# Kernel optimization log

Measured on AMD Instinct MI355X. Metric: run time of the kernel, lower is better.

## Reference

```python
import jax, jax.numpy as jnp
from jax import lax
import numpy as np

D_MODEL = 1024
BATCH = 32
SEQ = 2048
DEPTH = 1
DEC_BATCH = 16
DEC_SEQ = 16
PAST_LEN = 4096

CHUNK = 64
HEAD_DIM = 64
H_A = 8
H_B = 8
W_A = H_A * HEAD_DIM
W_B = H_B * HEAD_DIM
BAND_CHUNKS = 8
BAND_PAST = BAND_CHUNKS * CHUNK
BAND_LEN = BAND_PAST + CHUNK
MAX_REL = 128
Q_BLOCK = 128
PLE_DIM = 256
PEER_HEADS = 8
PEER_DK = 128
N_KEYS = 128
N_EXPERTS = N_KEYS * N_KEYS
PEER_TOPK = 16
PEER_TOKEN_BLOCK = 256
RMS_EPS = 1e-6
FORGET_BIAS_INIT = 3.0
IN_W = 3 * W_A + H_A + 3 * W_B + 2 * D_MODEL
IN_SPLITS = [int(s) for s in np.cumsum([W_A, W_A, W_A, H_A, W_B, W_B, W_B, D_MODEL])]


def rms_norm(x, g):
    xf = x.astype(jnp.float32)
    y = xf * lax.rsqrt(jnp.mean(xf * xf, axis=-1, keepdims=True) + RMS_EPS)
    return (y * g.astype(jnp.float32)).astype(x.dtype)


def mixer_projections(h, g_mix, w_in, b_f, qn_a, kn_a, qn_b, kn_b):
    B, T, _ = h.shape
    n1 = rms_norm(h, g_mix)
    z = n1 @ w_in
    qa, ka, va, fl, qb, kb, vb, ga, gb = jnp.split(z, IN_SPLITS, axis=-1)
    qa = rms_norm(qa.reshape(B, T, H_A, HEAD_DIM), qn_a)
    ka = rms_norm(ka.reshape(B, T, H_A, HEAD_DIM), kn_a)
    va = va.reshape(B, T, H_A, HEAD_DIM)
    qb = rms_norm(qb.reshape(B, T, H_B, HEAD_DIM), qn_b)
    kb = rms_norm(kb.reshape(B, T, H_B, HEAD_DIM), kn_b)
    vb = vb.reshape(B, T, H_B, HEAD_DIM)
    log_f = jax.nn.log_sigmoid(fl.astype(jnp.float32) + b_f.astype(jnp.float32))
    return qa, ka, va, log_f, qb, kb, vb, jax.nn.sigmoid(ga), jax.nn.sigmoid(gb)


def forgetting_attention_prompt(q, k, v, log_f):
    B, T, H, Dh = q.shape
    c = jnp.cumsum(log_f, axis=1)
    cT = c.transpose(0, 2, 1)
    nb = T // Q_BLOCK
    qb = q.reshape(B, nb, Q_BLOCK, H, Dh).transpose(1, 0, 2, 3, 4)
    cb = cT.reshape(B, H, nb, Q_BLOCK).transpose(2, 0, 1, 3)
    kpos = jnp.arange(T)
    scale = HEAD_DIM ** -0.5

    def block(args):
        i, qi, ci = args
        s = jnp.einsum('bqhd,bkhd->bhqk', qi, k).astype(jnp.float32) * scale
        s = s + ci[..., None] - cT[:, :, None, :]
        qpos = i * Q_BLOCK + jnp.arange(Q_BLOCK)
        s = jnp.where(kpos[None, :] <= qpos[:, None], s, -jnp.inf)
        p = jax.nn.softmax(s, axis=-1).astype(v.dtype)
        return jnp.einsum('bhqk,bkhd->bqhd', p, v)

    out = lax.map(block, (jnp.arange(nb), qb, cb))
    return out.transpose(1, 0, 2, 3, 4).reshape(B, T, H * Dh)


def forgetting_attention_sample(q, k_new, v_new, logf_new, k_cache, v_cache, logf_cache):
    B, n, H, Dh = q.shape
    P = k_cache.shape[1]
    k = jnp.concatenate([k_cache.astype(k_new.dtype), k_new], axis=1)
    v = jnp.concatenate([v_cache.astype(v_new.dtype), v_new], axis=1)
    c = jnp.cumsum(jnp.concatenate([logf_cache.astype(jnp.float32), logf_new], axis=1), axis=1)
    cT = c.transpose(0, 2, 1)
    s = jnp.einsum('bqhd,bkhd->bhqk', q, k).astype(jnp.float32) * (HEAD_DIM ** -0.5)
    s = s + cT[:, :, P:, None] - cT[:, :, None, :]
    mask = jnp.arange(P + n)[None, :] <= (P + jnp.arange(n))[:, None]
    s = jnp.where(mask, s, -jnp.inf)
    p = jax.nn.softmax(s, axis=-1).astype(v.dtype)
    return jnp.einsum('bhqk,bkhd->bqhd', p, v).reshape(B, n, H * Dh)


def rel_bias_lookup(rel_bias, rel):
    idx = jnp.clip(rel, -MAX_REL, MAX_REL) + MAX_REL
    return rel_bias[:, idx].astype(jnp.float32)


def chunk_band_prompt(q, k, v, rel_bias):
    B, T, H, Dh = q.shape
    nc = T // CHUNK
    kp = jnp.pad(k, ((0, 0), (BAND_PAST, 0), (0, 0), (0, 0)))
    vp = jnp.pad(v, ((0, 0), (BAND_PAST, 0), (0, 0), (0, 0)))
    qc = q.reshape(B, nc, CHUNK, H, Dh).transpose(1, 0, 2, 3, 4)
    i = jnp.arange(CHUNK)
    j = jnp.arange(BAND_LEN)
    bias = rel_bias_lookup(rel_bias, (j[None, :] - BAND_PAST) - i[:, None])
    scale = HEAD_DIM ** -0.5

    def chunk(args):
        c, qi = args
        kb = lax.dynamic_slice_in_dim(kp, c * CHUNK, BAND_LEN, axis=1)
        vb = lax.dynamic_slice_in_dim(vp, c * CHUNK, BAND_LEN, axis=1)
        s = jnp.einsum('bqhd,bkhd->bhqk', qi, kb).astype(jnp.float32) * scale + bias
        s = jnp.where(j >= BAND_PAST - c * CHUNK, s, -jnp.inf)
        p = jax.nn.softmax(s, axis=-1).astype(vb.dtype)
        return jnp.einsum('bhqk,bkhd->bqhd', p, vb)

    out = lax.map(chunk, (jnp.arange(nc), qc))
    return out.transpose(1, 0, 2, 3, 4).reshape(B, T, H * Dh)


def chunk_band_sample(q, k_new, v_new, k_cache, v_cache, rel_bias):
    B, n, H, Dh = q.shape
    L = k_cache.shape[1]
    k = jnp.concatenate([k_cache.astype(k_new.dtype), k_new], axis=1)
    v = jnp.concatenate([v_cache.astype(v_new.dtype), v_new], axis=1)
    i = jnp.arange(n)
    j = jnp.arange(L + n)
    bias = rel_bias_lookup(rel_bias, (j[None, :] - L) - i[:, None])
    s = jnp.einsum('bqhd,bkhd->bhqk', q, k).astype(jnp.float32) * (HEAD_DIM ** -0.5) + bias
    p = jax.nn.softmax(s, axis=-1).astype(v.dtype)
    return jnp.einsum('bhqk,bkhd->bqhd', p, v).reshape(B, n, H * Dh)


def peer_ffn(x, w_q, sub_keys, u, v):
    T, D = x.shape
    pad = (-T) % PEER_TOKEN_BLOCK
    xb = jnp.pad(x, ((0, pad), (0, 0))).reshape(-1, PEER_TOKEN_BLOCK, D)

    def block(xi):
        t = xi.shape[0]
        q = (xi @ w_q).reshape(t, PEER_HEADS, 2, PEER_DK // 2)
        s = jnp.einsum('thpc,hpnc->thpn', q, sub_keys).astype(jnp.float32)
        top_s, top_i = lax.top_k(s, PEER_TOPK)
        cand_s = (top_s[:, :, 0, :, None] + top_s[:, :, 1, None, :]).reshape(t, PEER_HEADS, PEER_TOPK * PEER_TOPK)
        cand_i = (top_i[:, :, 0, :, None] * N_KEYS + top_i[:, :, 1, None, :]).reshape(t, PEER_HEADS, PEER_TOPK * PEER_TOPK)
        best_s, pos = lax.top_k(cand_s, PEER_TOPK)
        idx = jnp.take_along_axis(cand_i, pos, axis=-1)
        g = jax.nn.softmax(best_s, axis=-1)
        hid = jax.nn.gelu(jnp.einsum('thkd,td->thk', u[idx], xi).astype(jnp.float32))
        wgt = (g * hid).astype(xi.dtype)
        return jnp.einsum('thk,thkd->td', wgt, v[idx])

    return lax.map(block, xb).reshape(-1, D)[:T]


def merge_and_channel(h, ya, yb, ga, gb, p_l, w_up_a, w_up_b, w_out, g_ffn, peer_wq, peer_subkeys,
                      peer_u, peer_v, g_ple, w_ple_gate, w_ple_proj):
    merged = ga * (ya @ w_up_a) + gb * (yb @ w_up_b)
    h = h + merged @ w_out
    B, T, D = h.shape
    n2 = rms_norm(h, g_ffn)
    h = h + peer_ffn(n2.reshape(B * T, D), peer_wq, peer_subkeys, peer_u, peer_v).reshape(B, T, D)
    gate = jax.nn.sigmoid(rms_norm(h, g_ple) @ w_ple_gate)
    return h + gate * (p_l @ w_ple_proj)


def setup_inputs(seed: int = 0) -> dict:
    key = jax.random.key(seed)
    ks = jax.random.split(key, 28)
    nrm = lambda k, shape, s=1.0: jax.random.normal(k, shape, jnp.float32) * s
    lb = min(BAND_PAST, PAST_LEN)
    return {
        "x_prompt": nrm(ks[0], (BATCH, SEQ, D_MODEL)),
        "x_sample": nrm(ks[1], (DEC_BATCH, DEC_SEQ, D_MODEL)),
        "cache_a_k": nrm(ks[2], (DEPTH, DEC_BATCH, PAST_LEN, H_A, HEAD_DIM)),
        "cache_a_v": nrm(ks[3], (DEPTH, DEC_BATCH, PAST_LEN, H_A, HEAD_DIM)),
        "cache_a_logf": jax.nn.log_sigmoid(nrm(ks[4], (DEPTH, DEC_BATCH, PAST_LEN, H_A)) + FORGET_BIAS_INIT),
        "cache_b_k": nrm(ks[5], (DEPTH, DEC_BATCH, lb, H_B, HEAD_DIM)),
        "cache_b_v": nrm(ks[6], (DEPTH, DEC_BATCH, lb, H_B, HEAD_DIM)),
        "p_prompt": nrm(ks[7], (DEPTH, BATCH, SEQ, PLE_DIM)),
        "p_sample": nrm(ks[8], (DEPTH, DEC_BATCH, DEC_SEQ, PLE_DIM)),
        "g_mix": 1.0 + nrm(ks[9], (DEPTH, D_MODEL), 0.02),
        "w_in": nrm(ks[10], (DEPTH, D_MODEL, IN_W), D_MODEL ** -0.5),
        "b_f": FORGET_BIAS_INIT + nrm(ks[11], (DEPTH, H_A), 0.1),
        "qn_a": 1.0 + nrm(ks[12], (DEPTH, HEAD_DIM), 0.02),
        "kn_a": 1.0 + nrm(ks[13], (DEPTH, HEAD_DIM), 0.02),
        "qn_b": 1.0 + nrm(ks[14], (DEPTH, HEAD_DIM), 0.02),
        "kn_b": 1.0 + nrm(ks[15], (DEPTH, HEAD_DIM), 0.02),
        "rel_bias_b": nrm(ks[16], (DEPTH, H_B, 2 * MAX_REL + 1), 0.1),
        "w_up_a": nrm(ks[17], (DEPTH, W_A, D_MODEL), W_A ** -0.5),
        "w_up_b": nrm(ks[18], (DEPTH, W_B, D_MODEL), W_B ** -0.5),
        "w_out": nrm(ks[19], (DEPTH, D_MODEL, D_MODEL), D_MODEL ** -0.5),
        "g_ffn": 1.0 + nrm(ks[20], (DEPTH, D_MODEL), 0.02),
        "peer_wq": nrm(ks[21], (DEPTH, D_MODEL, PEER_HEADS * PEER_DK), D_MODEL ** -0.5),
        "peer_subkeys": nrm(ks[22], (DEPTH, PEER_HEADS, 2, N_KEYS, PEER_DK // 2), (PEER_DK // 2) ** -0.5),
        "peer_u": nrm(ks[23], (DEPTH, N_EXPERTS, D_MODEL), D_MODEL ** -0.5),
        "peer_v": nrm(ks[24], (DEPTH, N_EXPERTS, D_MODEL), 0.25),
        "g_ple": 1.0 + nrm(ks[25], (DEPTH, D_MODEL), 0.02),
        "w_ple_gate": nrm(ks[26], (DEPTH, D_MODEL, D_MODEL), D_MODEL ** -0.5),
        "w_ple_proj": nrm(ks[27], (DEPTH, PLE_DIM, D_MODEL), PLE_DIM ** -0.5),
    }


def reference(x_prompt, x_sample, cache_a_k, cache_a_v, cache_a_logf, cache_b_k, cache_b_v, p_prompt, p_sample,
              g_mix, w_in, b_f, qn_a, kn_a, qn_b, kn_b, rel_bias_b, w_up_a, w_up_b, w_out, g_ffn,
              peer_wq, peer_subkeys, peer_u, peer_v, g_ple, w_ple_gate, w_ple_proj):
    hp, hs = x_prompt, x_sample
    akp, avp, afp, bkp, bvp = [], [], [], [], []
    aks, avs, afs, bks, bvs = [], [], [], [], []
    for l in range(DEPTH):
        proj = (g_mix[l], w_in[l], b_f[l], qn_a[l], kn_a[l], qn_b[l], kn_b[l])
        chan = (w_up_a[l], w_up_b[l], w_out[l], g_ffn[l], peer_wq[l], peer_subkeys[l], peer_u[l], peer_v[l],
                g_ple[l], w_ple_gate[l], w_ple_proj[l])
        qa, ka, va, lf, qb, kb, vb, ga, gb = mixer_projections(hp, *proj)
        ya = forgetting_attention_prompt(qa, ka, va, lf)
        yb = chunk_band_prompt(qb, kb, vb, rel_bias_b[l])
        hp = merge_and_channel(hp, ya, yb, ga, gb, p_prompt[l], *chan)
        akp.append(ka); avp.append(va); afp.append(lf)
        bkp.append(kb[:, -BAND_PAST:]); bvp.append(vb[:, -BAND_PAST:])
        qa, ka, va, lf, qb, kb, vb, ga, gb = mixer_projections(hs, *proj)
        ya = forgetting_attention_sample(qa, ka, va, lf, cache_a_k[l], cache_a_v[l], cache_a_logf[l])
        yb = chunk_band_sample(qb, kb, vb, cache_b_k[l], cache_b_v[l], rel_bias_b[l])
        hs = merge_and_channel(hs, ya, yb, ga, gb, p_sample[l], *chan)
        aks.append(ka); avs.append(va); afs.append(lf); bks.append(kb); bvs.append(vb)
    return (hp, hs,
            jnp.stack(akp), jnp.stack(avp), jnp.stack(afp), jnp.stack(bkp), jnp.stack(bvp),
# ... rest of the reference not shown
```

## Files before the change

kernel.hip:

```cpp
#include <hip/hip_runtime.h>
#include <hip/hip_cooperative_groups.h>
#include <cstdio>
namespace cg = cooperative_groups;

typedef unsigned short u16;
typedef unsigned int u32;
typedef short bf16x8 __attribute__((ext_vector_type(8)));
typedef short s16x4 __attribute__((ext_vector_type(4)));
typedef float f32x4 __attribute__((ext_vector_type(4)));
typedef unsigned int u32x4 __attribute__((ext_vector_type(4)));
typedef unsigned int u32x2 __attribute__((ext_vector_type(2)));
typedef __bf16 bf16x2_t __attribute__((ext_vector_type(2)));

#define DI __device__ __forceinline__
#define LAUNDER(x) asm volatile("" : "+v"(x))

constexpr int TP = 65536, TS = 256, TT = TP + TS;
constexpr float LOG2E = 1.4426950408889634f;
constexpr float EPS = 1e-6f;
constexpr float U_SCALE = 1024.f, V_SCALE = 128.f;

constexpr size_t O_AK_P = 67371008, O_AV_P = 100925440, O_AF_P = 134479872, O_BK_P = 135004160,
                 O_BV_P = 143392768, O_AK_S = 151781376, O_AV_S = 151912448, O_AF_S = 152043520,
                 O_BK_S = 152045568, O_BV_S = 152176640;

constexpr size_t SZ_ACT = (size_t)TT * 1024 * 2;
constexpr size_t SZ_HALF = (size_t)TT * 512 * 2;
constexpr size_t W_XB = 0;
constexpr size_t W_QKV = SZ_ACT;
constexpr size_t W_GA = W_QKV + 6 * SZ_HALF;
constexpr size_t W_GB = W_GA + SZ_ACT;
constexpr size_t W_PB = W_GB + SZ_ACT;
constexpr size_t W_WIN = W_PB + (size_t)TT * 256 * 2;
constexpr size_t W_WUPA = W_WIN + (size_t)5120 * 1024 * 2;
constexpr size_t W_WUPB = W_WUPA + 1024 * 512 * 2;
constexpr size_t W_WOUT = W_WUPB + 1024 * 512 * 2;
constexpr size_t W_WQ = W_WOUT + 1024 * 1024 * 2;
constexpr size_t W_WG = W_WQ + 1024 * 1024 * 2;
constexpr size_t W_WPP = W_WG + 1024 * 1024 * 2;
constexpr size_t W_UB = W_WPP + 1024 * 256 * 2;
constexpr size_t W_VB = W_UB + (size_t)16384 * 1024 * 2;
constexpr size_t W_SK = W_VB + (size_t)16384 * 1024 * 2;
constexpr size_t W_RS1 = W_SK + 131072 * 2;
constexpr size_t W_SSQ2 = W_RS1 + (size_t)TT * 4;
constexpr size_t W_RS3 = W_SSQ2 + (size_t)TT * 64;
constexpr size_t W_CUMP = W_RS3 + (size_t)TT * 4;
constexpr size_t W_CUMS = W_CUMP + (size_t)256 * 2048 * 4;
constexpr size_t W_SSQ3 = W_CUMS + (size_t)128 * 4112 * 4 + 1024;
constexpr size_t W_END = W_SSQ3 + (size_t)TT * 8 * 4;
constexpr size_t W_IDX = W_GA;
constexpr size_t W_G = W_GA + (size_t)32 * 1024 * 1024;
constexpr size_t SZ_PH = (size_t)TT * 128 * 4;


struct Params {
  const float *x_p, *x_s, *cak, *cav, *caf, *cbk, *cbv, *p_p, *p_s, *g_mix, *w_in, *b_f, *qn_a, *kn_a,
      *qn_b, *kn_b, *relb, *w_up_a, *w_up_b, *w_out, *g_ffn, *peer_wq, *peer_sk, *peer_u, *peer_v, *g_ple,
      *w_gate, *w_proj;
  float* out;
  char* ws;
};

constexpr int SMEM_BYTES = 128 * 129 * 4 + 2 * 64 * 17 * 4 + 256;

DI float* ph_slice(char* ws, int x) { return (float*)(ws + (x < 4 ? W_XB + (size_t)x * SZ_PH : W_GB + (size_t)(x - 4) * SZ_PH)); }
DI u16 f2bf(float x) { return __builtin_bit_cast(u16, (__bf16)x); }
DI float bf2f(u16 h) { return __uint_as_float(((u32)h) << 16); }
DI u32 pack2(float a, float b) { bf16x2_t v = {(__bf16)a, (__bf16)b}; return __builtin_bit_cast(u32, v); }
DI float wave_sum(float v) {
#pragma unroll
  for (int o = 32; o; o >>= 1) v += __shfl_xor(v, o);
  return v;
}
DI f32x4 mfma16(bf16x8 a, bf16x8 b, f32x4 c) { return __builtin_amdgcn_mfma_f32_16x16x32_bf16(a, b, c, 0, 0, 0); }
DI float sigmoidf_(float x) { return 1.f / (1.f + __expf(-x)); }
DI u32 mono(float x) { u32 u = __float_as_uint(x); u32 m = (u32)((int)u >> 31) | 0x80000000u; return u ^ m; }
DI float unmono(u32 k) { u32 m = ((k >> 31) - 1u) | 0x80000000u; return __uint_as_float(k ^ m); }
DI void insert16(u32 (&L)[16], u32 x) {
#pragma unroll
  for (int s = 0; s < 16; s++) { u32 mx = max(L[s], x); x = min(L[s], x); L[s] = mx; }
}
DI float gelu_tanh(float x) {
  float u = 0.7978845608028654f * (x + 0.044715f * x * x * x);
  float t = 1.f - 2.f / (1.f + __expf(2.f * u));
  return 0.5f * x * (1.f + t);
}

constexpr int GSTR = 72;
constexpr int GBUF = 2 * 128 * GSTR;
constexpr int RS_OFF = 2 * GBUF * 2;
DI void gemm_compute(const u16* As, const u16* Bs, f32x4 (&acc)[4][4], int wm, int wn, int r, int quad) {
#pragma unroll
  for (int ks = 0; ks < 2; ks++) {
    bf16x8 af[4], bfr[4];
#pragma unroll
    for (int mi = 0; mi < 4; mi++) af[mi] = *(const bf16x8*)(As + (wm * 64 + mi * 16 + r) * GSTR + ks * 32 + quad * 8);
#pragma unroll
    for (int ni = 0; ni < 4; ni++) bfr[ni] = *(const bf16x8*)(Bs + (wn * 64 + ni * 16 + r) * GSTR + ks * 32 + quad * 8);
#pragma unroll
    for (int mi = 0; mi < 4; mi++)
#pragma unroll
      for (int ni = 0; ni < 4; ni++) acc[mi][ni] = mfma16(af[mi], bfr[ni], acc[mi][ni]);
    if (ks == 0) __builtin_amdgcn_sched_barrier(0);
  }
}
DI void gemm_mainloop(const u16* __restrict__ A, int lda, const u16* __restrict__ B, int ldb, int K, u16* smem,
                      f32x4 (&acc)[4][4]) {
  const int tid = threadIdx.x, lane = tid & 63, w = tid >> 6, wm = w >> 1, wn = w & 1, r = lane & 15, quad = lane >> 4;
  u16* As0 = smem;
  u16* Bs0 = smem + 128 * GSTR;
  u16* As1 = smem + GBUF;
  u16* Bs1 = As1 + 128 * GSTR;
  u32x4 r0a[4], r0b[4], r1a[4], r1b[4];
  const int lrow = tid >> 3, lch = tid & 7;
  const u16* ap = A + (size_t)lrow * lda + lch * 8;
  const u16* bp = B + (size_t)lrow * ldb + lch * 8;
  const int lo = lrow * GSTR + lch * 8;
  const int nk = K >> 6, km = nk - 1;
// ... 272 lines not shown
      }
      {
        float v = lane < 16 ? P.out[O_AF_S + (size_t)(b * 16 + lane) * 8 + h] : 0.f;
#pragma unroll
        for (int o = 1; o < 64; o <<= 1) { float n = __shfl_up(v, o); if (lane >= o) v += n; }
        v += carry;
        if (lane < 16) CUMS[(size_t)rr * 4112 + 4096 + lane] = v * LOG2E;
      }
    }
  }
}

DI void phase1_tile(const Params& P, int mt, int nt, char* smem) {
  const int tid = threadIdx.x, lane = tid & 63, w = tid >> 6, wm = w >> 1, wn = w & 1, r = lane & 15, quad = lane >> 4;
  const int m0 = mt * 128, n0 = nt * 128;
  char* ws = P.ws;
  f32x4 acc[4][4];
  zero_acc(acc);
  gemm_mainloop((const u16*)(ws + W_XB) + (size_t)m0 * 1024, 1024, (const u16*)(ws + W_WIN) + (size_t)n0 * 1024, 1024, 1024,
                (u16*)smem, acc);
  float* Cs = (float*)smem;
  stage_acc(acc, Cs);
  const bool sample = m0 >= TP;
  const int c4 = tid & 31, rsub = tid >> 5;
  const float* RS1 = (const float*)(ws + W_RS1) + m0;
  if (n0 < 3072) {
    const int seg = n0 >> 9, hc = n0 & 511;
    const bool normed = (seg != 2 && seg != 5);
    const float* gain = seg == 0 ? P.qn_a : seg == 1 ? P.kn_a : seg == 3 ? P.qn_b : P.kn_b;
    const float qs = (seg == 0 || seg == 3) ? 0.125f * LOG2E : 1.f;
    f32x4 gn = (f32x4){1.f, 1.f, 1.f, 1.f};
    if (normed) gn = *(const f32x4*)(gain + (c4 & 15) * 4) * qs;
    u16* dp = (u16*)(ws + W_QKV + (size_t)seg * SZ_HALF) + (size_t)m0 * 512 + hc + c4 * 4;
    float* op = nullptr;
    if (seg == 1 || seg == 2) {
      op = sample ? P.out + (seg == 1 ? O_AK_S : O_AV_S) + (size_t)(m0 - TP) * 512 : P.out + (seg == 1 ? O_AK_P : O_AV_P) + (size_t)m0 * 512;
    } else if (seg == 4 || seg == 5) {
      if (sample) op = P.out + (seg == 4 ? O_BK_S : O_BV_S) + (size_t)(m0 - TP) * 512;
      else if ((m0 & 2047) >= 1536) op = P.out + (seg == 4 ? O_BK_P : O_BV_P) + ((size_t)(m0 >> 11) * 512 + ((m0 & 2047) - 1536)) * 512;
    }
    if (op) op += hc + c4 * 4;
#pragma unroll 4
    for (int p = 0; p < 16; p++) {
      const int row = p * 8 + rsub;
      f32x4 v = *(const f32x4*)(Cs + row * CSTR + c4 * 4) * RS1[row];
      if (normed) {
        float ss = v.x * v.x + v.y * v.y + v.z * v.z + v.w * v.w;
        ss += __shfl_xor(ss, 1);
        ss += __shfl_xor(ss, 2);
        ss += __shfl_xor(ss, 4);
        ss += __shfl_xor(ss, 8);
        v = v * gn * rsqrtf(ss * (1.f / 64.f) + EPS);
      }
      *(u32x2*)(dp + (size_t)row * 512) = pack4(v);
      if (op) *(f32x4*)(op + (size_t)row * 512) = v;
    }
  } else {
    u16* dp = (n0 < 4096 ? (u16*)(ws + W_GA) + (n0 - 3072) : (u16*)(ws + W_GB) + (n0 - 4096)) + (size_t)m0 * 1024 + c4 * 4;
#pragma unroll 4
    for (int p = 0; p < 16; p++) {
      const int row = p * 8 + rsub;
      f32x4 v = *(const f32x4*)(Cs + row * CSTR + c4 * 4) * RS1[row];
      v = (f32x4){sigmoidf_(v.x), sigmoidf_(v.y), sigmoidf_(v.z), sigmoidf_(v.w)};
      *(u32x2*)(dp + (size_t)row * 1024) = pack4(v);
    }
  }
}

constexpr int ASTR = 72;
constexpr int ASTAGE = 2 * 64 * ASTR * 2 + 256;
constexpr int TAB_OFF = 2 * ASTAGE;
struct AttnState { f32x4 o[4]; float m, l; };

DI s16x4 tr_read(const u16* p) {
  return __builtin_amdgcn_ds_read_tr16_b64_v4i16((__attribute__((address_space(3))) s16x4*)(p));
}

template <int MODE>
DI void attn_step(const u16* Ks, const u16* Vs, const bf16x8 (&qf)[2], AttnState& st, int kpos0, int qpos, int qlim,
                  float cq, const float* cum, const float* tab, bool domask) {
  const int lane = threadIdx.x & 63, r = lane & 15, quad = lane >> 4;
  const bool farband = (MODE == 1) && (kpos0 + 31 - (qpos - r) <= -128);
  f32x4 s[2];
#pragma unroll
  for (int t = 0; t < 2; t++) {
    f32x4 a4 = (f32x4){0.f, 0.f, 0.f, 0.f};
#pragma unroll
    for (int ks = 0; ks < 2; ks++) {
      bf16x8 kf = *(const bf16x8*)(Ks + (t * 16 + r) * ASTR + ks * 32 + quad * 8);
      a4 = mfma16(kf, qf[ks], a4);
    }
    s[t] = a4;
  }
#pragma unroll
  for (int t = 0; t < 2; t++) {
    const int kb = kpos0 + t * 16 + quad * 4;
    if (MODE == 0) {
      f32x4 c4 = *(const f32x4*)(cum + kb);
#pragma unroll
      for (int j = 0; j < 4; j++) s[t][j] += cq - c4[j];
    } else if (farband) {
      const float b0 = tab[0];
#pragma unroll
      for (int j = 0; j < 4; j++) s[t][j] += b0;
    } else {
#pragma unroll
      for (int j = 0; j < 4; j++) {
        int rel = kb + j - qpos;
        rel = min(max(rel, -128), 128) + 128;
        s[t][j] += tab[rel];
      }
    }
    if (domask) {
#pragma unroll
      for (int j = 0; j < 4; j++)
        if (kb + j > qlim) s[t][j] = -1e30f;
    }
// ... 245 lines not shown
  char* ws = P.ws;
  const u16* YA = (const u16*)(ws + W_XB);
  const u16* YB = YA + (size_t)TT * 512;
  const u16* GA = (const u16*)(ws + W_GA);
  const u16* GB = (const u16*)(ws + W_GB);
  u16* MRG = (u16*)(ws + W_QKV);
  f32x4 acc[4][4];
  zero_acc(acc);
  gemm_mainloop(YA + (size_t)m0 * 512, 512, (const u16*)(ws + W_WUPA) + (size_t)n0 * 512, 512, 512, (u16*)smem, acc);
  float* Cs = (float*)smem;
  const int c4 = tid & 31, rsub = tid >> 5;
  const size_t tofs = (size_t)m0 * 1024 + n0 + c4 * 4;
  stage_acc(acc, Cs);
#pragma unroll 4
  for (int p = 0; p < 16; p++) {
    const int row = p * 8 + rsub;
    const f32x4 v = *(const f32x4*)(Cs + row * CSTR + c4 * 4);
    const f32x4 gv = unpack4(*(const u32x2*)(GA + tofs + (size_t)row * 1024));
    *(u32x2*)(MRG + tofs + (size_t)row * 1024) = pack4(v * gv);
  }
  zero_acc(acc);
  gemm_mainloop(YB + (size_t)m0 * 512, 512, (const u16*)(ws + W_WUPB) + (size_t)n0 * 512, 512, 512, (u16*)smem, acc);
  stage_acc(acc, Cs);
#pragma unroll 4
  for (int p = 0; p < 16; p++) {
    const int row = p * 8 + rsub;
    const f32x4 v = *(const f32x4*)(Cs + row * CSTR + c4 * 4);
    const f32x4 gv = unpack4(*(const u32x2*)(GB + tofs + (size_t)row * 1024));
    const f32x4 m1 = unpack4(*(const u32x2*)(MRG + tofs + (size_t)row * 1024));
    *(u32x2*)(MRG + tofs + (size_t)row * 1024) = pack4(m1 + v * gv);
  }
}

DI void phase4_tile(const Params& P, int mt, int nt, char* smem) {
  const int tid = threadIdx.x, lane = tid & 63, w = tid >> 6, wm = w >> 1, wn = w & 1, r = lane & 15, quad = lane >> 4;
  const int m0 = mt * 128, n0 = nt * 128;
  char* ws = P.ws;
  const u16* MRG = (const u16*)(ws + W_QKV);
  u16* H1B = (u16*)(ws + W_QKV + SZ_ACT);
  float* SSQ2 = (float*)(ws + W_SSQ2);
  f32x4 acc[4][4];
  zero_acc(acc);
  gemm_mainloop(MRG + (size_t)m0 * 1024, 1024, (const u16*)(ws + W_WOUT) + (size_t)n0 * 1024, 1024, 1024, (u16*)smem, acc);
  const float* xb = m0 < TP ? P.x_p : P.x_s - (size_t)TP * 1024;
  float* Cs = (float*)smem;
  const int c4 = tid & 31, rsub = tid >> 5;
  const size_t tofs = (size_t)m0 * 1024 + n0 + c4 * 4;
  stage_acc(acc, Cs);
#pragma unroll 4
  for (int p = 0; p < 16; p++) {
    const int row = p * 8 + rsub;
    const f32x4 v = *(const f32x4*)(Cs + row * CSTR + c4 * 4);
    const f32x4 h1 = *(const f32x4*)(xb + tofs + (size_t)row * 1024) + v;
    *(f32x4*)(P.out + tofs + (size_t)row * 1024) = h1;
    *(u32x2*)(H1B + tofs + (size_t)row * 1024) = pack4(h1);
    float ss = h1.x * h1.x + h1.y * h1.y + h1.z * h1.z + h1.w * h1.w;
    ss += __shfl_xor(ss, 1);
    ss += __shfl_xor(ss, 2);
    ss += __shfl_xor(ss, 4);
    ss += __shfl_xor(ss, 8);
    ss += __shfl_xor(ss, 16);
    if (c4 == 0) SSQ2[(size_t)(m0 + row) * 16 + nt] = ss;
  }
}

DI void phase5_tile(const Params& P, int mt, int nt, char* smem) {
  const int tid = threadIdx.x, lane = tid & 63, w = tid >> 6, wm = w >> 1, wn = w & 1, r = lane & 15, quad = lane >> 4;
  const int m0 = mt * 128, n0 = nt * 128;
  char* ws = P.ws;
  const u16* H1B = (const u16*)(ws + W_QKV + SZ_ACT);
  u16* QP = (u16*)(ws + W_QKV + 2 * SZ_ACT);
  const float* SSQ2 = (const float*)(ws + W_SSQ2);
  float* rs_s = (float*)(smem + RS_OFF);
  __syncthreads();
  if (tid < 128) {
    float s = 0.f;
#pragma unroll
    for (int i = 0; i < 8; i++) s += SSQ2[(size_t)(m0 + tid) * 16 + i];
    rs_s[tid] = rsqrtf(s * (1.f / 1024.f) + EPS);
  }
  f32x4 acc[4][4];
  zero_acc(acc);
  gemm_mainloop(H1B + (size_t)m0 * 1024, 1024, (const u16*)(ws + W_WQ) + (size_t)n0 * 1024, 1024, 1024, (u16*)smem, acc);
  float* Cs = (float*)smem;
  const int c4 = tid & 31, rsub = tid >> 5;
  const size_t tofs = (size_t)m0 * 1024 + n0 + c4 * 4;
  stage_acc(acc, Cs);
#pragma unroll 4
  for (int p = 0; p < 16; p++) {
    const int row = p * 8 + rsub;
    const f32x4 v = *(const f32x4*)(Cs + row * CSTR + c4 * 4) * rs_s[row];
    *(u32x2*)(QP + tofs + (size_t)row * 1024) = pack4(v);
  }
}

DI void bitonic_merge16(u32 (&L)[16]) {
#pragma unroll
  for (int st = 8; st >= 1; st >>= 1)
#pragma unroll
    for (int i = 0; i < 16; i++)
      if ((i & st) == 0) { u32 hi = max(L[i], L[i + st]); u32 lo = min(L[i], L[i + st]); L[i] = hi; L[i + st] = lo; }
}
DI void bitonic_sort16(u32 (&L)[16]) {
#pragma unroll
  for (int k = 2; k <= 16; k <<= 1)
#pragma unroll
    for (int j = k >> 1; j > 0; j >>= 1)
// ... 123 lines not shown
        const u32 sl = m & 63u;
        const int i = tabi[sl], j = tabj[sl];
        const u32 au = lists[tid * 17 + i], bu = lists[(64 + tid) * 17 + j];
        val[s] = unmono(au & ~127u) + unmono(bu & ~127u);
        idx[s] = (au & 127u) * 128u + (bu & 127u);
        mx = fmaxf(mx, val[s]);
      }
      float sum = 0.f;
#pragma unroll
      for (int s = 0; s < 16; s++) { val[s] = __expf(val[s] - mx); sum += val[s]; }
      const float inv = 1.f / sum;
      const size_t so = ((size_t)(tok0 + tid) * 8 + h) * 16;
      {
        u32* ib = (u32*)(IDXo + (size_t)(tok0 + tid) * 128 + h * 2);
#pragma unroll
        for (int gg = 0; gg < 8; gg++) ib[gg * 8] = idx[gg] | (idx[gg + 8] << 16);
      }
#pragma unroll
      for (int s = 0; s < 4; s++)
        *(f32x4*)(Go + so + s * 4) = (f32x4){val[s * 4] * inv, val[s * 4 + 1] * inv, val[s * 4 + 2] * inv, val[s * 4 + 3] * inv};
    }
    __syncthreads();
  }
}

typedef float f32x2 __attribute__((ext_vector_type(2)));
DI float dot4_fp8(u32 w, float x0, float x1, float x2, float x3, float acc) {
  f32x2 lo = __builtin_amdgcn_cvt_pk_f32_fp8((int)w, false);
  f32x2 hi = __builtin_amdgcn_cvt_pk_f32_fp8((int)w, true);
  acc = fmaf(lo[0], x0, acc);
  acc = fmaf(lo[1], x1, acc);
  acc = fmaf(hi[0], x2, acc);
  acc = fmaf(hi[1], x3, acc);
  return acc;
}
DI void axpy4_fp8(u32 w, float wgt, float& o0, float& o1, float& o2, float& o3) {
  f32x2 lo = __builtin_amdgcn_cvt_pk_f32_fp8((int)w, false);
  f32x2 hi = __builtin_amdgcn_cvt_pk_f32_fp8((int)w, true);
  o0 = fmaf(wgt, lo[0], o0);
  o1 = fmaf(wgt, lo[1], o1);
  o2 = fmaf(wgt, hi[0], o2);
  o3 = fmaf(wgt, hi[1], o3);
}

struct RowSet { u32x4 r[16]; };
DI void gather_rows(RowSet& R, const unsigned char* base, u32 lofs, u32x4 ea, u32x4 eb) {
  const u32 ev[8] = {ea.x, ea.y, ea.z, ea.w, eb.x, eb.y, eb.z, eb.w};
#pragma unroll
  for (int i = 0; i < 8; i++) {
    R.r[2 * i] = *(const u32x4*)(base + (((ev[i] & 0xffffu) << 7) + lofs));
    R.r[2 * i + 1] = *(const u32x4*)(base + (((ev[i] >> 16) << 7) + lofs));
  }
}
DI void b1_compute(const RowSet& R, u32x4 xa, u32x4 xb, float* pr, int c, bool valid) {
  float xf[16];
  xf[0] = __uint_as_float(xa.x << 16); xf[1] = __uint_as_float(xa.x & 0xffff0000u);
  xf[2] = __uint_as_float(xa.y << 16); xf[3] = __uint_as_float(xa.y & 0xffff0000u);
  xf[4] = __uint_as_float(xa.z << 16); xf[5] = __uint_as_float(xa.z & 0xffff0000u);
  xf[6] = __uint_as_float(xa.w << 16); xf[7] = __uint_as_float(xa.w & 0xffff0000u);
  xf[8] = __uint_as_float(xb.x << 16); xf[9] = __uint_as_float(xb.x & 0xffff0000u);
  xf[10] = __uint_as_float(xb.y << 16); xf[11] = __uint_as_float(xb.y & 0xffff0000u);
  xf[12] = __uint_as_float(xb.z << 16); xf[13] = __uint_as_float(xb.z & 0xffff0000u);
  xf[14] = __uint_as_float(xb.w << 16); xf[15] = __uint_as_float(xb.w & 0xffff0000u);
  float p[16];
#pragma unroll
  for (int i = 0; i < 16; i++) {
    float a = dot4_fp8(R.r[i].x, xf[0], xf[1], xf[2], xf[3], 0.f);
    a = dot4_fp8(R.r[i].y, xf[4], xf[5], xf[6], xf[7], a);
    a = dot4_fp8(R.r[i].z, xf[8], xf[9], xf[10], xf[11], a);
    a = dot4_fp8(R.r[i].w, xf[12], xf[13], xf[14], xf[15], a);
    p[i] = a;
  }
#pragma unroll
  for (int i = 0; i < 8; i++) { float keep = (c & 4) ? p[i + 8] : p[i]; float send = (c & 4) ? p[i] : p[i + 8]; p[i] = keep + __shfl_xor(send, 4); }
#pragma unroll
  for (int i = 0; i < 4; i++) { float keep = (c & 2) ? p[i + 4] : p[i]; float send = (c & 2) ? p[i] : p[i + 4]; p[i] = keep + __shfl_xor(send, 2); }
#pragma unroll
  for (int i = 0; i < 2; i++) { float keep = (c & 1) ? p[i + 2] : p[i]; float send = (c & 1) ? p[i] : p[i + 2]; p[i] = keep + __shfl_xor(send, 1); }
  const int it0 = 2 * (c & 1) + 4 * ((c >> 1) & 1) + 8 * ((c >> 2) & 1);
  if (valid) {
    pr[it0 * 8] = p[0];
    pr[(it0 + 1) * 8] = p[1];
  }
}
DI void phase6b1(const Params& P) {
  const int lane = threadIdx.x & 63, g = lane >> 3, c = lane & 7;
  const int x = blockIdx.x & 7;
  const int wg = (blockIdx.x >> 3) * 4 + (threadIdx.x >> 6), nwg = (gridDim.x >> 3) * 4;
  char* ws = P.ws;
  const u16* H1B = (const u16*)(ws + W_QKV + SZ_ACT) + x * 128 + c * 16;
  const unsigned char* U8 = (const unsigned char*)(ws + W_UB) + ((size_t)x << 21);
  const u32 lofs = c * 16;
  const u16* IDX = (const u16*)(ws + W_IDX) + g * 16;
  float* PH = ph_slice(ws, x) + g;
  const int n = (TT - wg + nwg - 1) / nwg;
#define TOK(i) min(wg + (i) * nwg, TT - 1)
  int t0 = TOK(0), t1 = TOK(1);
  u32x4 eA0 = *(const u32x4*)(IDX + (size_t)t0 * 128), eA1 = *(const u32x4*)(IDX + (size_t)t0 * 128 + 8);
  u32x4 eB0 = *(const u32x4*)(IDX + (size_t)t1 * 128), eB1 = *(const u32x4*)(IDX + (size_t)t1 * 128 + 8);
  RowSet RA, RB;
  gather_rows(RA, U8, lofs, eA0, eA1);
  u32x4 xA0 = *(const u32x4*)(H1B + (size_t)t0 * 1024), xA1 = *(const u32x4*)(H1B + (size_t)t0 * 1024 + 8);
#pragma unroll 1
  for (int i = 0; i < n; i += 2) {
    gather_rows(RB, U8, lofs, eB0, eB1);
    const u32x4 xB0 = *(const u32x4*)(H1B + (size_t)t1 * 1024), xB1 = *(const u32x4*)(H1B + (size_t)t1 * 1024 + 8);
    const int t2 = TOK(i + 2);
    eA0 = *(const u32x4*)(IDX + (size_t)t2 * 128);
    eA1 = *(const u32x4*)(IDX + (size_t)t2 * 128 + 8);
    b1_compute(RA, xA0, xA1, PH + (size_t)t0 * 128, c, true);
    gather_rows(RA, U8, lofs, eA0, eA1);
    xA0 = *(const u32x4*)(H1B + (size_t)t2 * 1024);
    xA1 = *(const u32x4*)(H1B + (size_t)t2 * 1024 + 8);
    const int t3 = TOK(i + 3);
    eB0 = *(const u32x4*)(IDX + (size_t)t3 * 128);
    eB1 = *(const u32x4*)(IDX + (size_t)t3 * 128 + 8);
    b1_compute(RB, xB0, xB1, PH + (size_t)t1 * 128, c, i + 1 < n);
    t0 = t2;
    t1 = t3;
  }
}

DI void phase6w(const Params& P) {
  const int lane = threadIdx.x & 63;
  const int gw = blockIdx.x * 4 + (threadIdx.x >> 6), nw = gridDim.x * 4;
  char* ws = P.ws;
  float* G = (float*)(ws + W_G);
  const float* SSQ2 = (const float*)(ws + W_SSQ2);
  for (int t = gw; t < TT; t += nw) {
    float ssq = lane < 8 ? SSQ2[(size_t)t * 16 + lane] : 0.f;
    float h0 = 0.f, h1v = 0.f;
    {
      const float* ph = (const float*)(ws + W_XB) + (size_t)t * 128 + lane;
#pragma unroll
      for (int xs = 0; xs < 4; xs++) { h0 += ph[(size_t)xs * (SZ_PH / 4)]; h1v += ph[(size_t)xs * (SZ_PH / 4) + 64]; }
      ph = (const float*)(ws + W_GB) + (size_t)t * 128 + lane;
#pragma unroll
      for (int xs = 0; xs < 4; xs++) { h0 += ph[(size_t)xs * (SZ_PH / 4)]; h1v += ph[(size_t)xs * (SZ_PH / 4) + 64]; }
    }
    const float g0 = G[(size_t)t * 128 + lane];
    const float g1 = G[(size_t)t * 128 + 64 + lane];
    const float rs2 = rsqrtf(wave_sum(ssq) * (1.f / 1024.f) + EPS);
    const float w0 = g0 * gelu_tanh(rs2 * (1.f / U_SCALE) * h0) * (1.f / V_SCALE);
    const float w1 = g1 * gelu_tanh(rs2 * (1.f / U_SCALE) * h1v) * (1.f / V_SCALE);
    u16* wrow = (u16*)(G + (size_t)t * 128);
    wrow[(lane & 7) * 16 + (lane >> 3)] = f2bf(w0);
    wrow[(lane & 7) * 16 + 8 + (lane >> 3)] = f2bf(w1);
  }
}

DI void b2_compute(const RowSet& R, u32x4 w0, u32x4 w1, float* hp, u16* hb, float* sq, int g, int lane, bool valid) {
  const f32x2 hv = *(const f32x2*)hp;
  const u32 wv[8] = {w0.x, w0.y, w0.z, w0.w, w1.x, w1.y, w1.z, w1.w};
  float o[16];
#pragma unroll
  for (int i = 0; i < 16; i++) o[i] = 0.f;
#pragma unroll
  for (int i = 0; i < 16; i++) {
    u32 r0 = R.r[i].x, r1 = R.r[i].y, r2 = R.r[i].z, r3 = R.r[i].w;
    asm volatile("" : "+v"(r0), "+v"(r1), "+v"(r2), "+v"(r3) : "v"(o[0]), "v"(o[15]));
    const float wgt = (i & 1) ? __uint_as_float(wv[i >> 1] & 0xffff0000u) : __uint_as_float(wv[i >> 1] << 16);
    axpy4_fp8(r0, wgt, o[0], o[1], o[2], o[3]);
    axpy4_fp8(r1, wgt, o[4], o[5], o[6], o[7]);
    axpy4_fp8(r2, wgt, o[8], o[9], o[10], o[11]);
    axpy4_fp8(r3, wgt, o[12], o[13], o[14], o[15]);
  }
#pragma unroll
  for (int i = 0; i < 8; i++) { float keep = (g & 4) ? o[i + 8] : o[i]; float send = (g & 4) ? o[i] : o[i + 8]; o[i] = keep + __shfl_xor(send, 32); }
#pragma unroll
  for (int i = 0; i < 4; i++) { float keep = (g & 2) ? o[i + 4] : o[i]; float send = (g & 2) ? o[i] : o[i + 4]; o[i] = keep + __shfl_xor(send, 16); }
#pragma unroll
  for (int i = 0; i < 2; i++) { float keep = (g & 1) ? o[i + 2] : o[i]; float send = (g & 1) ? o[i] : o[i + 2]; o[i] = keep + __shfl_xor(send, 8); }
  const float a0 = hv.x + o[0], a1 = hv.y + o[1];
  const float ss = wave_sum(a0 * a0 + a1 * a1);
  if (valid) {
    *(f32x2*)hp = (f32x2){a0, a1};
    *(u32*)hb = pack2(a0, a1);
    if (lane == 0) *sq = ss;
  }
}
DI void phase6b2(const Params& P) {
  const int lane = threadIdx.x & 63, g = lane >> 3, c = lane & 7, w = threadIdx.x >> 6;
  const int x = blockIdx.x & 7;
  const int wg = (blockIdx.x >> 3) * 4 + w, nwg = (gridDim.x >> 3) * 4;
  char* ws = P.ws;
  const int col = x * 128 + c * 16 + 2 * (g & 1) + 4 * ((g >> 1) & 1) + 8 * ((g >> 2) & 1);
  u16* H1B = (u16*)(ws + W_QKV + SZ_ACT) + col;
  float* OUT = P.out + col;
  const unsigned char* V8 = (const unsigned char*)(ws + W_VB) + ((size_t)x << 21);
  const u32 lofs = c * 16;
  const u16* IDX = (const u16*)(ws + W_IDX) + g * 16;
  const u16* WG = (const u16*)(ws + W_G) + g * 16;
  float* SSQ3 = (float*)(ws + W_SSQ3) + x;
  const int n = (TT - wg + nwg - 1) / nwg;
  int t0 = TOK(0), t1 = TOK(1);
  u32x4 eA0 = *(const u32x4*)(IDX + (size_t)t0 * 128), eA1 = *(const u32x4*)(IDX + (size_t)t0 * 128 + 8);
  u32x4 eB0 = *(const u32x4*)(IDX + (size_t)t1 * 128), eB1 = *(const u32x4*)(IDX + (size_t)t1 * 128 + 8);
  RowSet RA, RB;
  gather_rows(RA, V8, lofs, eA0, eA1);
  u32x4 wA0 = *(const u32x4*)(WG + (size_t)t0 * 256), wA1 = *(const u32x4*)(WG + (size_t)t0 * 256 + 8);
#pragma unroll 1
  for (int i = 0; i < n; i += 2) {
    gather_rows(RB, V8, lofs, eB0, eB1);
    const u32x4 wB0 = *(const u32x4*)(WG + (size_t)t1 * 256), wB1 = *(const u32x4*)(WG + (size_t)t1 * 256 + 8);
    const int t2 = TOK(i + 2);
    eA0 = *(const u32x4*)(IDX + (size_t)t2 * 128);
    eA1 = *(const u32x4*)(IDX + (size_t)t2 * 128 + 8);
    b2_compute(RA, wA0, wA1, OUT + (size_t)t0 * 1024, H1B + (size_t)t0 * 1024, SSQ3 + (size_t)t0 * 8, g, lane, true);
    gather_rows(RA, V8, lofs, eA0, eA1);
    wA0 = *(const u32x4*)(WG + (size_t)t2 * 256);
    wA1 = *(const u32x4*)(WG + (size_t)t2 * 256 + 8);
    const int t3 = TOK(i + 3);
    eB0 = *(const u32x4*)(IDX + (size_t)t3 * 128);
    eB1 = *(const u32x4*)(IDX + (size_t)t3 * 128 + 8);
    b2_compute(RB, wB0, wB1, OUT + (size_t)t1 * 1024, H1B + (size_t)t1 * 1024, SSQ3 + (size_t)t1 * 8, g, lane, i + 1 < n);
    t0 = t2;
    t1 = t3;
  }
#undef TOK
}

DI void phase7_tile(const Params& P, int mt, int nt, char* smem) {
  const int tid = threadIdx.x, lane = tid & 63, w = tid >> 6, wm = w >> 1, wn = w & 1, r = lane & 15, quad = lane >> 4;
  const int m0 = mt * 128, n0 = nt * 128;
  char* ws = P.ws;
  const u16* H2B = (const u16*)(ws + W_QKV + SZ_ACT);
  const u16* PB = (const u16*)(ws + W_PB);
  const float* SSQ3 = (const float*)(ws + W_SSQ3);
  float* rs_s = (float*)(smem + RS_OFF);
  __syncthreads();
  if (tid < 128) {
    float q = 0.f;
#pragma unroll
    for (int i = 0; i < 8; i++) q += SSQ3[(size_t)(m0 + tid) * 8 + i];
    rs_s[tid] = rsqrtf(q * (1.f / 1024.f) + EPS);
  }
  u16* PJ = (u16*)(ws + W_QKV);
  f32x4 acc[4][4];
  zero_acc(acc);
  gemm_mainloop(PB + (size_t)m0 * 256, 256, (const u16*)(ws + W_WPP) + (size_t)n0 * 256, 256, 256, (u16*)smem, acc);
  float* Cs = (float*)smem;
  const int c4 = tid & 31, rsub = tid >> 5;
  const size_t tofs = (size_t)m0 * 1024 + n0 + c4 * 4;
  stage_acc(acc, Cs);
#pragma unroll 4
  for (int p = 0; p < 16; p++) {
    const int row = p * 8 + rsub;
    *(u32x2*)(PJ + tofs + (size_t)row * 1024) = pack4(*(const f32x4*)(Cs + row * CSTR + c4 * 4));
  }
  zero_acc(acc);
  gemm_mainloop(H2B + (size_t)m0 * 1024, 1024, (const u16*)(ws + W_WG) + (size_t)n0 * 1024, 1024, 1024, (u16*)smem, acc);
  stage_acc(acc, Cs);
#pragma unroll 4
  for (int p = 0; p < 16; p++) {
    const int row = p * 8 + rsub;
    const f32x4 v = *(const f32x4*)(Cs + row * CSTR + c4 * 4) * rs_s[row];
    const f32x4 pj = unpack4(*(const u32x2*)(PJ + tofs + (size_t)row * 1024));
    const f32x4 h2 = *(const f32x4*)(P.out + tofs + (size_t)row * 1024);
    const f32x4 gate = (f32x4){sigmoidf_(v.x), sigmoidf_(v.y), sigmoidf_(v.z), sigmoidf_(v.w)};
    *(f32x4*)(P.out + tofs + (size_t)row * 1024) = h2 + gate * pj;
  }
}

#define GEMM_TILES(NT, FN)                                                              \
  {                                                                                     \
    for (int t = blockIdx.x; t < 2 * (NT); t += gridDim.x) FN(P, 512 + t / (NT), t % (NT), smem); \
    const int x_ = blockIdx.x & 7, bpx_ = gridDim.x >> 3;                               \
    constexpr int NG_ = (NT) / 8;                                                       \
    for (int s_ = blockIdx.x >> 3; s_ < 64 * 8 * NG_; s_ += bpx_) {                     \
      const int R_ = s_ >> 6, q_ = s_ & 63;                                             \
      const int mg_ = R_ / NG_, ng_ = R_ % NG_;                                         \
      FN(P, ((mg_ * 8 + (q_ >> 3)) << 3) + x_, ng_ * 8 + (q_ & 7), smem);               \
    }                                                                                   \
  }

__global__ void __launch_bounds__(256, 2) fwd_megakernel(Params P) {
  __shared__ __attribute__((aligned(16))) char smem[SMEM_BYTES];
  cg::grid_group grid = cg::this_grid();
  phase0(P, smem);
  grid.sync();
  phase1_scans(P);
  GEMM_TILES(40, phase1_tile)
  grid.sync();
  phase2(P, smem);
  grid.sync();
  GEMM_TILES(8, phase3_tile)
  grid.sync();
  GEMM_TILES(8, phase4_tile)
  grid.sync();
  GEMM_TILES(8, phase5_tile)
  grid.sync();
  for (int t = blockIdx.x; t < TT / 64; t += gridDim.x) phase6a_unit(P, t, smem);
  grid.sync();
  phase6b1(P);
  grid.sync();
  phase6w(P);
  grid.sync();
  phase6b2(P);
  grid.sync();
  GEMM_TILES(8, phase7_tile)
}

extern "C" void kernel_launch(void* const* d_in, const int* in_sizes, int n_in, void* d_out, int out_size, void* d_ws,
                              size_t ws_size, hipStream_t stream) {
  static int grid_blocks = 0;
  if (!grid_blocks) {
    int dev = 0, cus = 0, per_cu = 0;
    hipGetDevice(&dev);
    hipDeviceGetAttribute(&cus, hipDeviceAttributeMultiprocessorCount, dev);
    hipOccupancyMaxActiveBlocksPerMultiprocessor(&per_cu, fwd_megakernel, 256, 0);
    if (per_cu > 2) per_cu = 2;
    if (per_cu < 1) per_cu = 1;
    grid_blocks = cus * per_cu;
// ... 12 lines not shown
```

Before: 5.359 ms.

## Keep residual stream in bf16 only; store PEER partials in bf16; nontemporal output stores

New measurement: 5.169 ms. 1.04x faster.

```diff
diff --git a/kernel.hip b/kernel.hip
--- a/kernel.hip
+++ b/kernel.hip
@@ -50,7 +50,7 @@
 constexpr size_t W_END = W_SSQ3 + (size_t)TT * 8 * 4;
 constexpr size_t W_IDX = W_GA;
 constexpr size_t W_G = W_GA + (size_t)32 * 1024 * 1024;
-constexpr size_t SZ_PH = (size_t)TT * 128 * 4;
+constexpr size_t SZ_PH = (size_t)TT * 128 * 2;
 
 
 struct Params {
@@ -63,7 +63,7 @@
 
 constexpr int SMEM_BYTES = 128 * 129 * 4 + 2 * 64 * 17 * 4 + 256;
 
-DI float* ph_slice(char* ws, int x) { return (float*)(ws + (x < 4 ? W_XB + (size_t)x * SZ_PH : W_GB + (size_t)(x - 4) * SZ_PH)); }
+DI u16* ph_slice(char* ws, int x) { return (u16*)(ws + W_XB + (size_t)x * SZ_PH); }
 DI u16 f2bf(float x) { return __builtin_bit_cast(u16, (__bf16)x); }
 DI float bf2f(u16 h) { return __uint_as_float(((u32)h) << 16); }
 DI u32 pack2(float a, float b) { bf16x2_t v = {(__bf16)a, (__bf16)b}; return __builtin_bit_cast(u32, v); }
@@ -442,8 +442,8 @@
         ss += __shfl_xor(ss, 8);
         v = v * gn * rsqrtf(ss * (1.f / 64.f) + EPS);
       }
-      *(u32x2*)(dp + (size_t)row * 512) = pack4(v);
-      if (op) *(f32x4*)(op + (size_t)row * 512) = v;
+      __builtin_nontemporal_store(pack4(v), (u32x2*)(dp + (size_t)row * 512));
+      if (op) __builtin_nontemporal_store(v, (f32x4*)(op + (size_t)row * 512));
     }
   } else {
     u16* dp = (n0 < 4096 ? (u16*)(ws + W_GA) + (n0 - 3072) : (u16*)(ws + W_GB) + (n0 - 4096)) + (size_t)m0 * 1024 + c4 * 4;
@@ -452,7 +452,7 @@
       const int row = p * 8 + rsub;
       f32x4 v = *(const f32x4*)(Cs + row * CSTR + c4 * 4) * RS1[row];
       v = (f32x4){sigmoidf_(v.x), sigmoidf_(v.y), sigmoidf_(v.z), sigmoidf_(v.w)};
-      *(u32x2*)(dp + (size_t)row * 1024) = pack4(v);
+      __builtin_nontemporal_store(pack4(v), (u32x2*)(dp + (size_t)row * 1024));
     }
   }
 }
@@ -804,7 +804,6 @@
     const int row = p * 8 + rsub;
     const f32x4 v = *(const f32x4*)(Cs + row * CSTR + c4 * 4);
     const f32x4 h1 = *(const f32x4*)(xb + tofs + (size_t)row * 1024) + v;
-    *(f32x4*)(P.out + tofs + (size_t)row * 1024) = h1;
     *(u32x2*)(H1B + tofs + (size_t)row * 1024) = pack4(h1);
     float ss = h1.x * h1.x + h1.y * h1.y + h1.z * h1.z + h1.w * h1.w;
     ss += __shfl_xor(ss, 1);
@@ -1034,7 +1033,7 @@
     R.r[2 * i + 1] = *(const u32x4*)(base + (((ev[i] >> 16) << 7) + lofs));
   }
 }
-DI void b1_compute(const RowSet& R, u32x4 xa, u32x4 xb, float* pr, int c, bool valid) {
+DI void b1_compute(const RowSet& R, u32x4 xa, u32x4 xb, u16* pr, int c, bool valid) {
   float xf[16];
   xf[0] = __uint_as_float(xa.x << 16); xf[1] = __uint_as_float(xa.x & 0xffff0000u);
   xf[2] = __uint_as_float(xa.y << 16); xf[3] = __uint_as_float(xa.y & 0xffff0000u);
@@ -1061,8 +1060,8 @@
   for (int i = 0; i < 2; i++) { float keep = (c & 1) ? p[i + 2] : p[i]; float send = (c & 1) ? p[i] : p[i + 2]; p[i] = keep + __shfl_xor(send, 1); }
   const int it0 = 2 * (c & 1) + 4 * ((c >> 1) & 1) + 8 * ((c >> 2) & 1);
   if (valid) {
-    pr[it0 * 8] = p[0];
-    pr[(it0 + 1) * 8] = p[1];
+    pr[it0 * 8] = f2bf(p[0]);
+    pr[(it0 + 1) * 8] = f2bf(p[1]);
   }
 }
 DI void phase6b1(const Params& P) {
@@ -1074,7 +1073,7 @@
   const unsigned char* U8 = (const unsigned char*)(ws + W_UB) + ((size_t)x << 21);
   const u32 lofs = c * 16;
   const u16* IDX = (const u16*)(ws + W_IDX) + g * 16;
-  float* PH = ph_slice(ws, x) + g;
+  u16* PH = ph_slice(ws, x) + g;
   const int n = (TT - wg + nwg - 1) / nwg;
 #define TOK(i) min(wg + (i) * nwg, TT - 1)
   int t0 = TOK(0), t1 = TOK(1);
@@ -1113,12 +1112,9 @@
     float ssq = lane < 8 ? SSQ2[(size_t)t * 16 + lane] : 0.f;
     float h0 = 0.f, h1v = 0.f;
     {
-      const float* ph = (const float*)(ws + W_XB) + (size_t)t * 128 + lane;
-#pragma unroll
-      for (int xs = 0; xs < 4; xs++) { h0 += ph[(size_t)xs * (SZ_PH / 4)]; h1v += ph[(size_t)xs * (SZ_PH / 4) + 64]; }
-      ph = (const float*)(ws + W_GB) + (size_t)t * 128 + lane;
-#pragma unroll
-      for (int xs = 0; xs < 4; xs++) { h0 += ph[(size_t)xs * (SZ_PH / 4)]; h1v += ph[(size_t)xs * (SZ_PH / 4) + 64]; }
+      const u16* ph = (const u16*)(ws + W_XB) + (size_t)t * 128 + lane;
+#pragma unroll
+      for (int xs = 0; xs < 8; xs++) { h0 += bf2f(ph[(size_t)xs * (SZ_PH / 2)]); h1v += bf2f(ph[(size_t)xs * (SZ_PH / 2) + 64]); }
     }
     const float g0 = G[(size_t)t * 128 + lane];
     const float g1 = G[(size_t)t * 128 + 64 + lane];
@@ -1131,8 +1127,8 @@
   }
 }
 
-DI void b2_compute(const RowSet& R, u32x4 w0, u32x4 w1, float* hp, u16* hb, float* sq, int g, int lane, bool valid) {
-  const f32x2 hv = *(const f32x2*)hp;
+DI void b2_compute(const RowSet& R, u32x4 w0, u32x4 w1, u16* hb, float* sq, int g, int lane, bool valid) {
+  const u32 hraw = *(const u32*)hb;
   const u32 wv[8] = {w0.x, w0.y, w0.z, w0.w, w1.x, w1.y, w1.z, w1.w};
   float o[16];
 #pragma unroll
@@ -1153,10 +1149,9 @@
   for (int i = 0; i < 4; i++) { float keep = (g & 2) ? o[i + 4] : o[i]; float send = (g & 2) ? o[i] : o[i + 4]; o[i] = keep + __shfl_xor(send, 16); }
 #pragma unroll
   for (int i = 0; i < 2; i++) { float keep = (g & 1) ? o[i + 2] : o[i]; float send = (g & 1) ? o[i] : o[i + 2]; o[i] = keep + __shfl_xor(send, 8); }
-  const float a0 = hv.x + o[0], a1 = hv.y + o[1];
+  const float a0 = __uint_as_float(hraw << 16) + o[0], a1 = __uint_as_float(hraw & 0xffff0000u) + o[1];
   const float ss = wave_sum(a0 * a0 + a1 * a1);
   if (valid) {
-    *(f32x2*)hp = (f32x2){a0, a1};
     *(u32*)hb = pack2(a0, a1);
     if (lane == 0) *sq = ss;
   }
@@ -1168,7 +1163,6 @@
   char* ws = P.ws;
   const int col = x * 128 + c * 16 + 2 * (g & 1) + 4 * ((g >> 1) & 1) + 8 * ((g >> 2) & 1);
   u16* H1B = (u16*)(ws + W_QKV + SZ_ACT) + col;
-  float* OUT = P.out + col;
   const unsigned char* V8 = (const unsigned char*)(ws + W_VB) + ((size_t)x << 21);
   const u32 lofs = c * 16;
   const u16* IDX = (const u16*)(ws + W_IDX) + g * 16;
@@ -1188,14 +1182,14 @@
     const int t2 = TOK(i + 2);
     eA0 = *(const u32x4*)(IDX + (size_t)t2 * 128);
     eA1 = *(const u32x4*)(IDX + (size_t)t2 * 128 + 8);
-    b2_compute(RA, wA0, wA1, OUT + (size_t)t0 * 1024, H1B + (size_t)t0 * 1024, SSQ3 + (size_t)t0 * 8, g, lane, true);
+    b2_compute(RA, wA0, wA1, H1B + (size_t)t0 * 1024, SSQ3 + (size_t)t0 * 8, g, lane, true);
     gather_rows(RA, V8, lofs, eA0, eA1);
     wA0 = *(const u32x4*)(WG + (size_t)t2 * 256);
     wA1 = *(const u32x4*)(WG + (size_t)t2 * 256 + 8);
     const int t3 = TOK(i + 3);
     eB0 = *(const u32x4*)(IDX + (size_t)t3 * 128);
     eB1 = *(const u32x4*)(IDX + (size_t)t3 * 128 + 8);
-    b2_compute(RB, wB0, wB1, OUT + (size_t)t1 * 1024, H1B + (size_t)t1 * 1024, SSQ3 + (size_t)t1 * 8, g, lane, i + 1 < n);
+    b2_compute(RB, wB0, wB1, H1B + (size_t)t1 * 1024, SSQ3 + (size_t)t1 * 8, g, lane, i + 1 < n);
     t0 = t2;
     t1 = t3;
   }
@@ -1238,9 +1232,9 @@
     const int row = p * 8 + rsub;
     const f32x4 v = *(const f32x4*)(Cs + row * CSTR + c4 * 4) * rs_s[row];
     const f32x4 pj = unpack4(*(const u32x2*)(PJ + tofs + (size_t)row * 1024));
-    const f32x4 h2 = *(const f32x4*)(P.out + tofs + (size_t)row * 1024);
+    const f32x4 h2 = unpack4(*(const u32x2*)(H2B + tofs + (size_t)row * 1024));
     const f32x4 gate = (f32x4){sigmoidf_(v.x), sigmoidf_(v.y), sigmoidf_(v.z), sigmoidf_(v.w)};
-    *(f32x4*)(P.out + tofs + (size_t)row * 1024) = h2 + gate * pj;
+    __builtin_nontemporal_store(h2 + gate * pj, (f32x4*)(P.out + tofs + (size_t)row * 1024));
   }
 }
 
```
